# Kernel tuning notes

Measured on AMD Instinct MI355X. Metric: run time of the kernel, lower is better.

Reference implementation:

```python
import math
import jax, jax.numpy as jnp
from jax import lax
import numpy as np

D_MODEL = 1024
BATCH = 8
SEQ = 2048
DEPTH = 2
DEC_BATCH = 128
DEC_SEQ = 4

HEAD_DIM = 128
MIX_WIDTH = D_MODEL // 2
N_HEADS = MIX_WIDTH // HEAD_DIM
N_BRANCH = 3
CONV_W = 4
D_FF = 4 * D_MODEL
CHUNK = 64
EPS = 1e-6

_SPLIT_SIZES = [MIX_WIDTH] * 4 + [N_HEADS] * 2 \
    + [MIX_WIDTH] * 4 + [N_HEADS] * 2 \
    + [MIX_WIDTH] * 4 \
    + [D_MODEL] * N_BRANCH
IN_COLS = sum(_SPLIT_SIZES)


def rmsnorm(x, w):
    xf = x.astype(jnp.float32)
    y = xf * lax.rsqrt(jnp.mean(xf * xf, -1, keepdims=True) + EPS)
    return (y * w.astype(jnp.float32)).astype(x.dtype)


def head_rms(x):
    return x * lax.rsqrt(jnp.mean(x * x, -1, keepdims=True) + EPS)


def l2n(x):
    return x * lax.rsqrt(jnp.sum(x * x, -1, keepdims=True) + EPS)


def heads(x):
    b, t, _ = x.shape
    return x.reshape(b, t, N_HEADS, HEAD_DIM).transpose(0, 2, 1, 3)


def unheads(x):
    b, h, t, d = x.shape
    return x.transpose(0, 2, 1, 3).reshape(b, t, h * d)


def to_chunks(x, c):
    b, h, t = x.shape[:3]
    x = x.reshape(b, h, t // c, c, *x.shape[3:])
    return jnp.moveaxis(x, 2, 0)


def from_chunks(y):
    y = jnp.moveaxis(y, 0, 2)
    return y.reshape(y.shape[0], y.shape[1], -1, *y.shape[4:])


def split_cols(proj):
    idx = [int(i) for i in np.cumsum(_SPLIT_SIZES)[:-1]]
    return jnp.split(proj, idx, axis=-1)


def mlstm_scan(q, k, v, i_log, f_log, C0, n0, m0):
    t_len = q.shape[2]
    c = math.gcd(t_len, CHUNK)
    causal = jnp.tril(jnp.ones((c, c), bool))

    def step(carry, inp):
        C, n, m = carry
        qc, kc, vc, ic, fc = inp
        b = jnp.cumsum(fc, -1)
        a = b + m[..., None]
        D = b[..., :, None] - b[..., None, :] + ic[..., None, :]
        D = jnp.where(causal, D, -jnp.inf)
        mt = jnp.maximum(a, jnp.max(D, -1))
        P = jnp.einsum('bhtd,bhsd->bhts', qc, kc) * jnp.exp(D - mt[..., None])
        w_st = jnp.exp(a - mt)
        num = jnp.einsum('bhts,bhsv->bhtv', P, vc) + w_st[..., None] * jnp.einsum('bhtk,bhkv->bhtv', qc, C)
        den = jnp.sum(P, -1) + w_st * jnp.einsum('bhtk,bhk->bht', qc, n)
        h = num / jnp.maximum(jnp.abs(den), jnp.exp(-mt))[..., None]
        m_new = mt[..., -1]
        ws = jnp.exp(D[..., -1, :] - m_new[..., None])
        wc = jnp.exp(a[..., -1] - m_new)
        C_new = wc[..., None, None] * C + jnp.einsum('bhs,bhsk,bhsv->bhkv', ws, kc, vc)
        n_new = wc[..., None] * n + jnp.einsum('bhs,bhsk->bhk', ws, kc)
        return (C_new, n_new, m_new), h

    xs = tuple(to_chunks(z, c) for z in (q, k, v, i_log, f_log))
    (C, n, m), h = lax.scan(step, (C0, n0, m0), xs)
    return from_chunks(h), C, n, m


def gdn_scan(q, k, v, beta, logg, S0):
    t_len = q.shape[2]
    dv = v.shape[-1]
    c = math.gcd(t_len, CHUNK)
    incl = jnp.tril(jnp.ones((c, c), bool))
    strict = jnp.tril(jnp.ones((c, c), bool), -1)
    eye = jnp.eye(c, dtype=jnp.float32)

    def step(S, inp):
        qc, kc, vc, bc, gc = inp
        G = jnp.cumsum(gc, -1)
        decay = jnp.exp(jnp.where(incl, G[..., :, None] - G[..., None, :], -jnp.inf))
        kk = jnp.einsum('bhtd,bhsd->bhts', kc, kc)
        A = eye + jnp.where(strict, bc[..., :, None] * kk * decay, 0.0)
        rhs = jnp.concatenate([bc[..., None] * vc, (bc * jnp.exp(G))[..., None] * kc], -1)
        sol = lax.linalg.triangular_solve(A, rhs, left_side=True, lower=True, unit_diagonal=True)
        u, w = sol[..., :dv], sol[..., dv:]
        v_new = u - jnp.einsum('bhtk,bhkv->bhtv', w, S)
        qk = jnp.einsum('bhtd,bhsd->bhts', qc, kc) * decay
        o = jnp.einsum('bhtk,bhkv->bhtv', qc * jnp.exp(G)[..., None], S) \
            + jnp.einsum('bhts,bhsv->bhtv', qk, v_new)
        GL = G[..., -1]
        S_new = jnp.exp(GL)[..., None, None] * S \
            + jnp.einsum('bhsk,bhsv->bhkv', kc * jnp.exp(GL[..., None] - G)[..., None], v_new)
        return S_new, o

    xs = tuple(to_chunks(z, c) for z in (q, k, v, beta, logg))
    S, o = lax.scan(step, S0, xs)
    return from_chunks(o), S


def hgrn_scan(q, k, v, f_log, S0):
    t_len = q.shape[2]
    c = math.gcd(t_len, CHUNK)
    incl = jnp.tril(jnp.ones((c, c), bool))

    def step(S, inp):
        qc, kc, vc, fc = inp
        Bc = jnp.cumsum(fc, 2)
        diff = Bc[:, :, :, None, :] - Bc[:, :, None, :, :]
        diff = jnp.where(incl[..., None], diff, -jnp.inf)
        A = jnp.einsum('bhtk,bhsk,bhtsk->bhts', qc, kc, jnp.exp(diff))
        o = jnp.einsum('bhtk,bhkv->bhtv', qc * jnp.exp(Bc), S) + jnp.einsum('bhts,bhsv->bhtv', A, vc)
        BL = Bc[:, :, -1]
        S_new = jnp.exp(BL)[..., None] * S \
            + jnp.einsum('bhsk,bhsv->bhkv', kc * jnp.exp(BL[:, :, None] - Bc), vc)
        return S_new, o

    xs = tuple(to_chunks(z, c) for z in (q, k, v, f_log))
    S, o = lax.scan(step, S0, xs)
    return from_chunks(o), S


def mixer(xn, p, st):
    f32 = jnp.float32
    t_len = xn.shape[1]
    proj = jnp.einsum('btd,dc->btc', xn, p['w_in']).astype(f32)
    (ml_q, ml_k, ml_v, ml_o, ml_i, ml_f,
     gd_q, gd_k, gd_v, gd_z, gd_b, gd_a,
     hg_q, hg_f, hg_i, hg_g,
     gate_a, gate_b, gate_c) = split_cols(proj)
    C0, n0, m0, S0_gd, conv0, S0_hg = st

    i_log = jnp.swapaxes(ml_i + p['ml_i_bias'].astype(f32), 1, 2)
    f_log = jnp.swapaxes(jax.nn.log_sigmoid(ml_f + p['ml_f_bias'].astype(f32)), 1, 2)
    h, C1, n1, m1 = mlstm_scan(heads(ml_q), heads(ml_k) * HEAD_DIM ** -0.5, heads(ml_v),
                               i_log, f_log, C0.astype(f32), n0.astype(f32), m0.astype(f32))
    y_ml = unheads(head_rms(h)) * p['ml_norm_w'].astype(f32) * jax.nn.sigmoid(ml_o)

    qkv = jnp.concatenate([gd_q, gd_k, gd_v], -1)
    buf = jnp.concatenate([conv0.astype(f32), qkv], 1)
    cw = p['gd_conv_w'].astype(f32)
    conv = sum(buf[:, j:j + t_len] * cw[j] for j in range(CONV_W))
    conv = jax.nn.silu(conv)
    conv1 = buf[:, t_len:]
    cq, ck, cv = jnp.split(conv, 3, axis=-1)
    beta = jnp.swapaxes(jax.nn.sigmoid(gd_b), 1, 2)
    logg = jnp.swapaxes(-jnp.exp(p['gd_A_log'].astype(f32))
                        * jax.nn.softplus(gd_a + p['gd_dt_bias'].astype(f32)), 1, 2)
    o_gd, S1_gd = gdn_scan(l2n(heads(cq)) * HEAD_DIM ** -0.5, l2n(heads(ck)), heads(cv),
                           beta, logg, S0_gd.astype(f32))
    y_gd = unheads(head_rms(o_gd) * p['gd_norm_w'].astype(f32)) * jax.nn.silu(gd_z)

    lb = p['hg_lb'].astype(f32)
    g_f = lb + (1.0 - lb) * jax.nn.sigmoid(hg_f)
    k_hg = (1.0 - lb) * jax.nn.sigmoid(-hg_f)
    o_hg, S1_hg = hgrn_scan(heads(jax.nn.silu(hg_q)), heads(k_hg), heads(hg_i),
                            heads(jnp.log(g_f)), S0_hg.astype(f32))
    y_hg = rmsnorm(unheads(o_hg), p['hg_norm_w']) * jax.nn.silu(hg_g)

    ys = jnp.stack([y_ml, y_gd, y_hg], 2)
    br = jnp.einsum('btnw,nwd->btnd', ys, p['w_branch'].astype(f32))
    gates = jax.nn.sigmoid(jnp.stack([gate_a, gate_b, gate_c], 2))
    merged = jnp.sum(gates * br, 2).astype(xn.dtype)
    out = jnp.einsum('btd,de->bte', merged, p['w_out'])
    return out, (C1, n1, m1, S1_gd, conv1, S1_hg)


def run_group(x, states, params):
    new = [[] for _ in range(len(states))]
    for l in range(DEPTH):
        p = {name: arr[l] for name, arr in params.items()}
        mix, st = mixer(rmsnorm(x, p['norm1_w']), p, tuple(s[l] for s in states))
        x = x + mix
        xn = rmsnorm(x, p['norm2_w'])
        hid = jnp.square(jax.nn.relu(xn @ p['w_up']))
        x = x + hid @ p['w_down']
        for lst, s in zip(new, st):
            lst.append(s)
    return x, tuple(jnp.stack(s) for s in new)


def setup_inputs(seed: int = 0) -> dict:
    key = jax.random.key(seed)
    ks = iter(jax.random.split(key, 32))

    def nrm(shape, s):
        return jax.random.normal(next(ks), shape, jnp.float32) * s

    W, H, Dh, D = MIX_WIDTH, N_HEADS, HEAD_DIM, D_MODEL
    dt = jnp.exp(jax.random.uniform(next(ks), (DEPTH, H), jnp.float32, math.log(1e-3), math.log(1e-1)))
    inp = {}
    inp['x_prompt'] = nrm((BATCH, SEQ, D), 1.0)
    inp['x_sample'] = nrm((DEC_BATCH, DEC_SEQ, D), 1.0)
    inp['state_mlstm_C'] = nrm((DEPTH, DEC_BATCH, H, Dh, Dh), 0.3)
    inp['state_mlstm_n'] = nrm((DEPTH, DEC_BATCH, H, Dh), 0.3)
    inp['state_mlstm_m'] = nrm((DEPTH, DEC_BATCH, H), 1.0)
    inp['state_gdn_S'] = nrm((DEPTH, DEC_BATCH, H, Dh, Dh), 0.3)
    inp['state_gdn_conv'] = nrm((DEPTH, DEC_BATCH, CONV_W - 1, 3 * W), 1.0)
    inp['state_hgrn_S'] = nrm((DEPTH, DEC_BATCH, H, Dh, Dh), 0.5)
    inp['norm1_w'] = 1.0 + nrm((DEPTH, D), 0.1)
    inp['w_in'] = nrm((DEPTH, D, IN_COLS), D ** -0.5)
    inp['ml_i_bias'] = nrm((DEPTH, H), 0.1)
    inp['ml_f_bias'] = jnp.linspace(3.0, 6.0, H, dtype=jnp.float32) + nrm((DEPTH, H), 0.1)
    inp['ml_norm_w'] = 1.0 + nrm((DEPTH, W), 0.1)
    inp['gd_conv_w'] = nrm((DEPTH, CONV_W, 3 * W), 0.5)
    inp['gd_A_log'] = jnp.log(jax.random.uniform(next(ks), (DEPTH, H), jnp.float32, 1.0, 16.0))
    inp['gd_dt_bias'] = dt + jnp.log(-jnp.expm1(-dt))
    inp['gd_norm_w'] = 1.0 + nrm((DEPTH, Dh), 0.1)
    inp['hg_lb_logits'] = nrm((DEPTH, W), 0.5)
    inp['hg_norm_w'] = 1.0 + nrm((DEPTH, W), 0.1)
    inp['w_branch'] = nrm((DEPTH, N_BRANCH, W, D), W ** -0.5)
    inp['w_out'] = nrm((DEPTH, D, D), D ** -0.5)
    inp['norm2_w'] = 1.0 + nrm((DEPTH, D), 0.1)
    inp['w_up'] = nrm((DEPTH, D, D_FF), D ** -0.5)
    inp['w_down'] = nrm((DEPTH, D_FF, D), 0.5 * D_FF ** -0.5)
    inp['final_norm_w'] = 1.0 + nrm((D,), 0.1)
    return inp


def reference(x_prompt, x_sample, state_mlstm_C, state_mlstm_n, state_mlstm_m, state_gdn_S,
              state_gdn_conv, state_hgrn_S, norm1_w, w_in, ml_i_bias, ml_f_bias, ml_norm_w,
              gd_conv_w, gd_A_log, gd_dt_bias, gd_norm_w, hg_lb_logits, hg_norm_w, w_branch,
              w_out, norm2_w, w_up, w_down, final_norm_w):
    f32 = jnp.float32
    sm = jax.nn.softmax(hg_lb_logits.astype(f32), axis=0)
    hg_lb = jnp.cumsum(sm, axis=0) - sm[0:1]
    params = dict(norm1_w=norm1_w, w_in=w_in, ml_i_bias=ml_i_bias, ml_f_bias=ml_f_bias,
                  ml_norm_w=ml_norm_w, gd_conv_w=gd_conv_w, gd_A_log=gd_A_log,
                  gd_dt_bias=gd_dt_bias, gd_norm_w=gd_norm_w, hg_lb=hg_lb, hg_norm_w=hg_norm_w,
                  w_branch=w_branch, w_out=w_out, norm2_w=norm2_w, w_up=w_up, w_down=w_down)

    bp = x_prompt.shape[0]
    zero_states = (jnp.zeros((DEPTH, bp, N_HEADS, HEAD_DIM, HEAD_DIM), f32),
                   jnp.zeros((DEPTH, bp, N_HEADS, HEAD_DIM), f32),
# ... rest of the reference not shown
```

## Files before the change

### kernel.hip

```cpp
#include <hip/hip_runtime.h>
#include <hip/hip_cooperative_groups.h>
#include <cstdio>
namespace cg = cooperative_groups;

typedef unsigned short u16;
using bf16x8 = __attribute__((ext_vector_type(8))) short;
using f32x4 = __attribute__((ext_vector_type(4))) float;
typedef float v2f __attribute__((ext_vector_type(2)));

#define DEVI __device__ __forceinline__

constexpr int D = 1024;
constexpr int MP = 16384, MS = 512, M = MP + MS;
constexpr int NPROJ = 6144, NPROJ_PAD = 6272;
constexpr int INC = 9232;
constexpr int DFF = 4096;
constexpr int NTHREADS = 512;
constexpr int LDS_BYTES = 132 * 1024;
constexpr int LDX = 1088, LDH = 4160, LDY = 1600, LDW1 = 1088, LDWB = 576, LDWD = 4160;

constexpr size_t OFF_Y = 0;
constexpr size_t OFF_P_MC = (size_t)M * D;
constexpr size_t OFF_P_MN = OFF_P_MC + 2ull * 8 * 4 * 128 * 128;
constexpr size_t OFF_P_MM = OFF_P_MN + 2ull * 8 * 4 * 128;
// ... 143 lines not shown
    float* xr = x + (size_t)m * D;
    float4 v[4];
    float ss = 0.f;
#pragma unroll
    for (int i = 0; i < 4; ++i) {
      v[i] = ((const float4*)xr)[lane + 64 * i];
      ss += v[i].x * v[i].x + v[i].y * v[i].y + v[i].z * v[i].z + v[i].w * v[i].w;
    }
    ss = wave_sum(ss);
    const float rstd = rsqrtf(ss * (1.f / 1024.f) + 1e-6f);
#pragma unroll
    for (int i = 0; i < 4; ++i) {
      const float4 wv = ((const float4*)w)[lane + 64 * i];
      float4 o;
      o.x = v[i].x * rstd * wv.x; o.y = v[i].y * rstd * wv.y; o.z = v[i].z * rstd * wv.z; o.w = v[i].w * rstd * wv.w;
      ((float4*)xr)[lane + 64 * i] = o;
    }
  }
}

constexpr int LDS_S = 64;

struct GemmOp { const u16* A; const u16* B; int lda, ldb, K, koff; };

DEVI bool tile_map(int it, int vcu, int MT, int NT, int& mt, int& nt) {
  const int G = gridDim.x;
  const int t = it * G + vcu;
  if (t >= MT * NT) return false;
  constexpr int GM = 4;
  const int gsize = GM * NT;
  const int g = t / gsize, tl = t - g * gsize;
  int gsz = MT - g * GM;
  if (gsz > GM) gsz = GM;
  mt = g * GM + (tl % gsz);
  nt = tl / gsz;
  return true;
}
DEVI int koff_of(int mt, int nt) { return (nt & 7) + 2 * (mt & 3); }

template <int WMT, int WNT>
DEVI void zero_acc(f32x4 (&acc)[WMT][WNT]) {
#pragma unroll
  for (int i = 0; i < WMT; ++i)
#pragma unroll
    for (int j = 0; j < WNT; ++j) acc[i][j] = f32x4{0.f, 0.f, 0.f, 0.f};
}

#define PF_PARAMS uint4 &pa0, uint4 &pa1, uint4 &pa2, uint4 &pa3, uint4 &pb0, uint4 &pb1, uint4 &qa0, uint4 &qa1, uint4 &qa2, uint4 &qa3, uint4 &qb0, uint4 &qb1
#define PF_ARGS pa0, pa1, pa2, pa3, pb0, pb1, qa0, qa1, qa2, qa3, qb0, qb1
#define PF_DECL uint4 pa0 = uint4{0, 0, 0, 0}, pa1 = pa0, pa2 = pa0, pa3 = pa0, pb0 = pa0, pb1 = pa0, qa0 = pa0, qa1 = pa0, qa2 = pa0, qa3 = pa0, qb0 = pa0, qb1 = pa0
template <int WMT, int WNT>
DEVI void gemm_core(const GemmOp cur, const GemmOp nxt, bool primed, PF_PARAMS, f32x4 (&acc)[WMT][WNT], u16* smem) {
  constexpr int BM = 64 * WMT, BN = 32 * WNT;
  constexpr int ACH = BM * 8 / NTHREADS, BCH = BN * 8 / NTHREADS;
  static_assert(BCH == 2 && (ACH == 2 || ACH == 4), "chunk counts");
  u16* sA = smem;
  u16* sB = smem + 2 * BM * LDS_S;
  const int tid = otid(), lane = tid & 63, w = tid >> 6, wm = w >> 1, wn = w & 1;
  const int fr = lane & 15, fq = lane >> 4;
  const int crow = tid >> 3, ckc = tid & 7;
  const int wsw = (ckc ^ (crow & 7)) * 8;
  const int rsw0 = (fq ^ (fr & 7)) * 8;
  const u16* Ag = cur.A + (size_t)crow * cur.lda + ckc * 8;
  const u16* Bg = cur.B + (size_t)crow * cur.ldb + ckc * 8;
  const int nk = cur.K >> 6, km = nk - 1, kmn = (nxt.K >> 6) - 1;
#define GLOADX(S, AP, BP, LA, LB, KO)                                                 \
  do {                                                                                \
    S##a0 = *(const uint4*)((AP) + (KO));                                           \
    S##a1 = *(const uint4*)((AP) + (size_t)64 * (LA) + (KO));                       \
    if (ACH == 4) {                                                                   \
      S##a2 = *(const uint4*)((AP) + (size_t)128 * (LA) + (KO));                    \
      S##a3 = *(const uint4*)((AP) + (size_t)192 * (LA) + (KO));                    \
    }                                                                                 \
    S##b0 = *(const uint4*)((BP) + (KO));                                           \
    S##b1 = *(const uint4*)((BP) + (size_t)64 * (LB) + (KO));                       \
  } while (0)
#define GLOADC(S, T) GLOADX(S, Ag, Bg, cur.lda, cur.ldb, ((((T) + cur.koff) & km) * 64))
#define GLOADN(S, T) GLOADX(S, An, Bn, nxt.lda, nxt.ldb, ((((T) + nxt.koff) & kmn) * 64))
#define SSTORE(S, NB)                                                                 \
  do {                                                                                \
    u16* dA = sA + ((NB) * BM + crow) * LDS_S + wsw;                                  \
    u16* dB = sB + ((NB) * BN + crow) * LDS_S + wsw;                                  \
    *(uint4*)(dA) = S##a0;                                                          \
    *(uint4*)(dA + 64 * LDS_S) = S##a1;                                             \
    if (ACH == 4) {                                                                   \
      *(uint4*)(dA + 128 * LDS_S) = S##a2;                                          \
      *(uint4*)(dA + 192 * LDS_S) = S##a3;                                          \
    }                                                                                 \
    *(uint4*)(dB) = S##b0;                                                          \
    *(uint4*)(dB + 64 * LDS_S) = S##b1;                                             \
  } while (0)
#define LOADFR(BUF)                                                                   \
  do {                                                                                \
    const u16* cA = sA + ((BUF) * BM + wm * 16 * WMT + fr) * LDS_S;                   \
    const u16* cB = sB + ((BUF) * BN + wn * 16 * WNT + fr) * LDS_S;                   \
    _Pragma("unroll") for (int ks = 0; ks < 2; ++ks) {                                \
      const int so = rsw0 ^ (ks * 32);                                                \
      _Pragma("unroll") for (int i = 0; i < WMT; ++i) af[ks][i] = *(const bf16x8*)(cA + i * 16 * LDS_S + so);  \
      _Pragma("unroll") for (int j = 0; j < WNT; ++j) bfr[ks][j] = *(const bf16x8*)(cB + j * 16 * LDS_S + so); \
    }                                                                                 \
  } while (0)
#define MFMAS()                                                                       \
  do {                                                                                \
    _Pragma("unroll") for (int ks = 0; ks < 2; ++ks)                                  \
      _Pragma("unroll") for (int i = 0; i < WMT; ++i)                                 \
        _Pragma("unroll") for (int j = 0; j < WNT; ++j)                               \
          acc[i][j] = __builtin_amdgcn_mfma_f32_16x16x32_bf16(bfr[ks][j], af[ks][i], acc[i][j], 0, 0, 0);  \
  } while (0)
#define HALF(BUF, SS, LOADSTMT)                                                       \
  do {                                                                                \
    LOADFR(BUF);                                                                      \
    __builtin_amdgcn_sched_barrier(0);                                                \
    SSTORE(SS, (BUF) ^ 1);                                                            \
    LOADSTMT;                                                                         \
    __builtin_amdgcn_sched_barrier(0);                                                \
    MFMAS();                                                                          \
    __builtin_amdgcn_sched_barrier(0);                                                \
    __syncthreads();                                                                  \
  } while (0)
  bf16x8 af[2][WMT], bfr[2][WNT];
  if (!primed) {
    GLOADC(p, 0);
    SSTORE(p, 0);
    __builtin_amdgcn_sched_barrier(0);
    GLOADC(q, 1);
    __builtin_amdgcn_sched_barrier(0);
    GLOADC(p, 2);
    __builtin_amdgcn_sched_barrier(0);
    __syncthreads();
  }
#pragma unroll 1
  for (int kt = 0; kt + 4 < nk; kt += 2) {
    HALF(0, q, GLOADC(q, kt + 3));
    HALF(1, p, GLOADC(p, kt + 4));
  }
  HALF(0, q, GLOADC(q, nk - 1));
  const u16* An = nxt.A + (size_t)crow * nxt.lda + ckc * 8;
  const u16* Bn = nxt.B + (size_t)crow * nxt.ldb + ckc * 8;
  HALF(1, p, GLOADN(p, 0));
  HALF(0, q, GLOADN(q, 1));
  HALF(1, p, GLOADN(p, 2));
#undef GLOADX
#undef GLOADC
#undef GLOADN
#undef SSTORE
#undef LOADFR
#undef MFMAS
#undef HALF
}

#define PFB_PARAMS uint4 &pa0, uint4 &pa1, uint4 &pa2, uint4 &pa3, uint4 &pb0, uint4 &pb1, uint4 &pb2, uint4 &pb3
#define PFB_ARGS pa0, pa1, pa2, pa3, pb0, pb1, pb2, pb3
#define PFB_DECL uint4 pa0 = uint4{0, 0, 0, 0}, pa1 = pa0, pa2 = pa0, pa3 = pa0, pb0 = pa0, pb1 = pa0, pb2 = pa0, pb3 = pa0
DEVI void gemm_core_big(const GemmOp cur, const GemmOp nxt, bool primed, PFB_PARAMS, f32x4 (&acc)[4][8], u16* smem) {
  u16* sA = smem;
  u16* sB = smem + 2 * 256 * LDS_S;
  const int tid = otid(), lane = tid & 63, w = tid >> 6, wm = w >> 1, wn = w & 1;
  const int fr = lane & 15, fq = lane >> 4;
  const int crow = tid >> 3, ckc = tid & 7;
  const int wsw = (ckc ^ (crow & 7)) * 8;
  const int rsw0 = (fq ^ (fr & 7)) * 8;
  const u16* Ag = cur.A + (size_t)crow * cur.lda + ckc * 8;
  const u16* Bg = cur.B + (size_t)crow * cur.ldb + ckc * 8;
  const int nk = cur.K >> 6, km = nk - 1, kmn = (nxt.K >> 6) - 1;
#define BGLOADX(AP, BP, LA, LB, KO)                                                   \
  do {                                                                                \
    pa0 = *(const uint4*)((AP) + (KO));                                             \
    pa1 = *(const uint4*)((AP) + (size_t)64 * (LA) + (KO));                         \
    pa2 = *(const uint4*)((AP) + (size_t)128 * (LA) + (KO));                        \
    pa3 = *(const uint4*)((AP) + (size_t)192 * (LA) + (KO));                        \
    pb0 = *(const uint4*)((BP) + (KO));                                             \
    pb1 = *(const uint4*)((BP) + (size_t)64 * (LB) + (KO));                         \
    pb2 = *(const uint4*)((BP) + (size_t)128 * (LB) + (KO));                        \
    pb3 = *(const uint4*)((BP) + (size_t)192 * (LB) + (KO));                        \
  } while (0)
#define BGLOADC(T) BGLOADX(Ag, Bg, cur.lda, cur.ldb, ((((T) + cur.koff) & km) * 64))
#define BGLOADN(T) BGLOADX(An, Bn, nxt.lda, nxt.ldb, ((((T) + nxt.koff) & kmn) * 64))
#define BSSTORE(NB)                                                                   \
  do {                                                                                \
    u16* dA = sA + ((NB) * 256 + crow) * LDS_S + wsw;                                 \
    u16* dB = sB + ((NB) * 256 + crow) * LDS_S + wsw;                                 \
    *(uint4*)(dA) = pa0;                                                            \
    *(uint4*)(dA + 64 * LDS_S) = pa1;                                               \
    *(uint4*)(dA + 128 * LDS_S) = pa2;                                              \
    *(uint4*)(dA + 192 * LDS_S) = pa3;                                              \
    *(uint4*)(dB) = pb0;                                                            \
    *(uint4*)(dB + 64 * LDS_S) = pb1;                                               \
    *(uint4*)(dB + 128 * LDS_S) = pb2;                                              \
    *(uint4*)(dB + 192 * LDS_S) = pb3;                                              \
  } while (0)
#define BLOADFR(BUF, KS)                                                              \
  do {                                                                                \
    const u16* cA = sA + ((BUF) * 256 + wm * 64 + fr) * LDS_S + (rsw0 ^ ((KS) * 32)); \
    const u16* cB = sB + ((BUF) * 256 + wn * 128 + fr) * LDS_S + (rsw0 ^ ((KS) * 32)); \
    _Pragma("unroll") for (int i = 0; i < 4; ++i) af[i] = *(const bf16x8*)(cA + i * 16 * LDS_S);  \
    _Pragma("unroll") for (int j = 0; j < 4; ++j) bfr[j] = *(const bf16x8*)(cB + j * 16 * LDS_S); \
  } while (0)
#define BLOADB2(BUF, KS)                                                              \
  do {                                                                                \
    const u16* cB = sB + ((BUF) * 256 + wn * 128 + 64 + fr) * LDS_S + (rsw0 ^ ((KS) * 32)); \
    _Pragma("unroll") for (int j = 0; j < 4; ++j) bfr[j] = *(const bf16x8*)(cB + j * 16 * LDS_S); \
  } while (0)
#define BMFMAS(JO)                                                                    \
  do {                                                                                \
    _Pragma("unroll") for (int i = 0; i < 4; ++i)                                     \
      _Pragma("unroll") for (int j = 0; j < 4; ++j)                                   \
        acc[i][(JO) + j] = __builtin_amdgcn_mfma_f32_16x16x32_bf16(bfr[j], af[i], acc[i][(JO) + j], 0, 0, 0);  \
  } while (0)
#define BHALF(BUF, LOADSTMT)                                                          \
  do {                                                                                \
    BLOADFR(BUF, 0);                                                                  \
    __builtin_amdgcn_sched_barrier(0);                                                \
    BSSTORE((BUF) ^ 1);                                                               \
    LOADSTMT;                                                                         \
    __builtin_amdgcn_sched_barrier(0);                                                \
    BMFMAS(0);                                                                        \
    __builtin_amdgcn_sched_barrier(0);                                                \
    BLOADB2(BUF, 0);                                                                  \
    __builtin_amdgcn_sched_barrier(0);                                                \
    BMFMAS(4);                                                                        \
    __builtin_amdgcn_sched_barrier(0);                                                \
    BLOADFR(BUF, 1);                                                                  \
    __builtin_amdgcn_sched_barrier(0);                                                \
    BMFMAS(0);                                                                        \
    __builtin_amdgcn_sched_barrier(0);                                                \
    BLOADB2(BUF, 1);                                                                  \
    __builtin_amdgcn_sched_barrier(0);                                                \
    BMFMAS(4);                                                                        \
    __builtin_amdgcn_sched_barrier(0);                                                \
    __syncthreads();                                                                  \
  } while (0)
  bf16x8 af[4], bfr[4];
  if (!primed) {
    BGLOADC(0);
    BSSTORE(0);
    __builtin_amdgcn_sched_barrier(0);
    BGLOADC(1);
    __builtin_amdgcn_sched_barrier(0);
    __syncthreads();
  }
#pragma unroll 1
  for (int kt = 0; kt + 2 < nk; kt += 2) {
    BHALF(0, BGLOADC(kt + 2));
    BHALF(1, BGLOADC(kt + 3));
  }
  const u16* An = nxt.A + (size_t)crow * nxt.lda + ckc * 8;
  const u16* Bn = nxt.B + (size_t)crow * nxt.ldb + ckc * 8;
  BHALF(0, BGLOADN(0));
  BHALF(1, BGLOADN(1));
#undef BGLOADX
#undef BGLOADC
#undef BGLOADN
#undef BSSTORE
#undef BLOADFR
#undef BLOADB2
#undef BMFMAS
#undef BHALF
}

DEVI void phase_proj(const Params& p, int l, int vcu, u16* smem) {
  const u16* xn = (const u16*)(p.ws + WS_XN);
  const u16* wt = (const u16*)(p.ws + WS_WT_IN) + (size_t)l * NPROJ_PAD * LDW1;
  u16* proj = (u16*)(p.ws + WS_PROJ);
  float* small = (float*)(p.ws + WS_SMALL);
  constexpr int NT = 25, MT = M / 256;
  PFB_DECL;
  int mt, nt;
  bool have = tile_map(0, vcu, MT, NT, mt, nt);
  for (int it = 0; have; ++it) {
    const int m0 = mt * 256, n0 = nt * 256;
    const GemmOp cur{xn + (size_t)m0 * LDX, wt + (size_t)n0 * LDW1, LDX, LDW1, 1024, koff_of(mt, nt)};
    int mtn, ntn;
    const bool haven = tile_map(it + 1, vcu, MT, NT, mtn, ntn);
    GemmOp nxt = cur;
    if (haven) { nxt.A = xn + (size_t)(mtn * 256) * LDX; nxt.B = wt + (size_t)(ntn * 256) * LDW1; nxt.koff = koff_of(mtn, ntn); }
    f32x4 acc[4][8];
    zero_acc(acc);
    gemm_core_big(cur, nxt, it > 0, PFB_ARGS, acc, smem);
    const int tid_ = otid(); const int lane = tid_ & 63, w = tid_ >> 6, wm = w >> 1, wn = w & 1, fr = lane & 15, fq = lane >> 4;
#pragma unroll
    for (int i = 0; i < 4; ++i)
#pragma unroll
      for (int j = 0; j < 8; ++j) {
        const int m = m0 + wm * 64 + i * 16 + fr, n = n0 + wn * 128 + j * 16 + fq * 4;
        if (n < NPROJ) {
          uint2 o;
          o.x = pk2(acc[i][j][0], acc[i][j][1]);
          o.y = pk2(acc[i][j][2], acc[i][j][3]);
          *(uint2*)(proj + (size_t)m * NPROJ + n) = o;
        } else if (n < NPROJ + 16) {
          *(float4*)(small + (size_t)m * 16 + (n - NPROJ)) = float4{acc[i][j][0], acc[i][j][1], acc[i][j][2], acc[i][j][3]};
        }
      }
    have = haven; mt = mtn; nt = ntn;
  }
}

DEVI void phase_up(const Params& p, int l, int vcu, u16* smem) {
  const u16* xn = (const u16*)(p.ws + WS_XN);
  const u16* wt = (const u16*)(p.ws + WS_WT_UP) + (size_t)l * 4096 * LDW1;
  u16* hid = (u16*)(p.ws + WS_PROJ);
  constexpr int NT = DFF / 256, MT = M / 256;
  PFB_DECL;
  int mt, nt;
  bool have = tile_map(0, vcu, MT, NT, mt, nt);
  for (int it = 0; have; ++it) {
    const int m0 = mt * 256, n0 = nt * 256;
    const GemmOp cur{xn + (size_t)m0 * LDX, wt + (size_t)n0 * LDW1, LDX, LDW1, 1024, koff_of(mt, nt)};
    int mtn, ntn;
    const bool haven = tile_map(it + 1, vcu, MT, NT, mtn, ntn);
    GemmOp nxt = cur;
    if (haven) { nxt.A = xn + (size_t)(mtn * 256) * LDX; nxt.B = wt + (size_t)(ntn * 256) * LDW1; nxt.koff = koff_of(mtn, ntn); }
    f32x4 acc[4][8];
    zero_acc(acc);
    gemm_core_big(cur, nxt, it > 0, PFB_ARGS, acc, smem);
    const int tid_ = otid(); const int lane = tid_ & 63, w = tid_ >> 6, wm = w >> 1, wn = w & 1, fr = lane & 15, fq = lane >> 4;
#pragma unroll
    for (int i = 0; i < 4; ++i)
#pragma unroll
      for (int j = 0; j < 8; ++j) {
        const int m = m0 + wm * 64 + i * 16 + fr, n = n0 + wn * 128 + j * 16 + fq * 4;
        float r0 = fmaxf(acc[i][j][0], 0.f), r1 = fmaxf(acc[i][j][1], 0.f), r2 = fmaxf(acc[i][j][2], 0.f), r3 = fmaxf(acc[i][j][3], 0.f);
        uint2 o;
        o.x = pk2(r0 * r0, r1 * r1);
        o.y = pk2(r2 * r2, r3 * r3);
        *(uint2*)(hid + (size_t)m * LDH + n) = o;
      }
    have = haven; mt = mtn; nt = ntn;
  }
}

DEVI void phase_merge(const Params& p, int l, int vcu, u16* smem) {
  const u16* xn = (const u16*)(p.ws + WS_XN);
  const u16* y = (const u16*)(p.ws + WS_OBUF);
  const u16* wg = (const u16*)(p.ws + WS_WT_GATE) + (size_t)l * 3072 * LDW1;
  const u16* wb = (const u16*)(p.ws + WS_WT_BR) + (size_t)l * 3 * 1024 * LDWB;
  u16* merged = (u16*)(p.ws + WS_CONV);
  const int tid_ = otid(); const int lane = tid_ & 63, w = tid_ >> 6, wm = w >> 1, wn = w & 1, fr = lane & 15, fq = lane >> 4;
  constexpr int NT = D / 128, MT = M / 128;
  PF_DECL;
  int mt, nt;
  bool have = tile_map(0, vcu, MT, NT, mt, nt);
  for (int it = 0; have; ++it) {
    const int m0 = mt * 128, n0 = nt * 128;
    const int ko = koff_of(mt, nt);
    int mtn, ntn;
    const bool haven = tile_map(it + 1, vcu, MT, NT, mtn, ntn);
    f32x4 accM[2][4];
    zero_acc(accM);
#pragma unroll 1
    for (int b = 0; b < 3; ++b) {
      f32x4 accG[2][4], accB[2][4];
      zero_acc(accG);
      const GemmOp gate{xn + (size_t)m0 * LDX, wg + ((size_t)b * 1024 + n0) * LDW1, LDX, LDW1, 1024, ko};
      const GemmOp br{y + (size_t)m0 * LDY + b * 512, wb + ((size_t)b * 1024 + n0) * LDWB, LDY, LDWB, 512, ko};
      GemmOp after = gate;
      if (b < 2) {
        after.B = wg + ((size_t)(b + 1) * 1024 + n0) * LDW1;
      } else if (haven) {
        after.A = xn + (size_t)(mtn * 128) * LDX;
        after.B = wg + (size_t)(ntn * 128) * LDW1;
        after.koff = koff_of(mtn, ntn);
      }
      gemm_core<2, 4>(gate, br, (it > 0) || (b > 0), PF_ARGS, accG, smem);
      unsigned gpk[2][4][2];
#pragma unroll
      for (int i = 0; i < 2; ++i)
#pragma unroll
        for (int j = 0; j < 4; ++j) {
          gpk[i][j][0] = pk2(sigm(accG[i][j][0]), sigm(accG[i][j][1]));
          gpk[i][j][1] = pk2(sigm(accG[i][j][2]), sigm(accG[i][j][3]));
        }
      zero_acc(accB);
      gemm_core<2, 4>(br, after, true, PF_ARGS, accB, smem);
#pragma unroll
      for (int i = 0; i < 2; ++i)
#pragma unroll
        for (int j = 0; j < 4; ++j) {
          accM[i][j][0] += bflo(gpk[i][j][0]) * accB[i][j][0];
          accM[i][j][1] += bfhi(gpk[i][j][0]) * accB[i][j][1];
          accM[i][j][2] += bflo(gpk[i][j][1]) * accB[i][j][2];
          accM[i][j][3] += bfhi(gpk[i][j][1]) * accB[i][j][3];
        }
    }
#pragma unroll
    for (int i = 0; i < 2; ++i)
#pragma unroll
      for (int j = 0; j < 4; ++j) {
        const int m = m0 + wm * 32 + i * 16 + fr, n = n0 + wn * 64 + j * 16 + fq * 4;
        uint2 o;
        o.x = pk2(accM[i][j][0], accM[i][j][1]);
        o.y = pk2(accM[i][j][2], accM[i][j][3]);
        *(uint2*)(merged + (size_t)m * LDX + n) = o;
      }
    have = haven; mt = mtn; nt = ntn;
  }
}

DEVI void phase_resid(const u16* A, int lda, int K, const u16* wt, int ldb, const float* xin_p, const float* xin_s, float* xout, int vcu, u16* smem) {
  for (int t = vcu; t < 256; t += gridDim.x) {
    PFB_DECL;
    int mt, nt;
    tile_map(0, t, 64, 4, mt, nt);
    const int m0 = mt * 256, n0 = nt * 256;
    const GemmOp cur{A + (size_t)m0 * lda, wt + (size_t)n0 * ldb, lda, ldb, K, koff_of(mt, nt)};
    f32x4 acc[4][8];
    zero_acc(acc);
    gemm_core_big(cur, cur, false, PFB_ARGS, acc, smem);
    const int tid_ = otid(); const int lane = tid_ & 63, w = tid_ >> 6, wm = w >> 1, wn = w & 1, fr = lane & 15, fq = lane >> 4;
#pragma unroll
    for (int i = 0; i < 4; ++i)
#pragma unroll
      for (int j = 0; j < 8; ++j) {
        const int m = m0 + wm * 64 + i * 16 + fr, n = n0 + wn * 128 + j * 16 + fq * 4;
        const float4 xv = *(const float4*)(xin_p + (size_t)m * D + n);
        float4 o;
        o.x = xv.x + acc[i][j][0]; o.y = xv.y + acc[i][j][1]; o.z = xv.z + acc[i][j][2]; o.w = xv.w + acc[i][j][3];
        *(float4*)(xout + (size_t)m * D + n) = o;
        if ((j & 1) == 1) __builtin_amdgcn_sched_barrier(0);
      }
  }
  {
    PF_DECL;
    bool first = true;
    for (int t = vcu; t < 32; t += gridDim.x) {
      const int mt = (MP / 128) + (t >> 3), nt = t & 7;
      const int m0 = mt * 128, n0 = nt * 128;
      const GemmOp cur{A + (size_t)m0 * lda, wt + (size_t)n0 * ldb, lda, ldb, K, koff_of(mt, nt)};
      f32x4 acc[2][4];
      zero_acc(acc);
      gemm_core<2, 4>(cur, cur, !first, PF_ARGS, acc, smem);
      const int tid_ = otid(); const int lane = tid_ & 63, w = tid_ >> 6, wm = w >> 1, wn = w & 1, fr = lane & 15, fq = lane >> 4;
      first = false;
#pragma unroll
      for (int i = 0; i < 2; ++i)
#pragma unroll
        for (int j = 0; j < 4; ++j) {
          const int m = m0 + wm * 32 + i * 16 + fr, n = n0 + wn * 64 + j * 16 + fq * 4;
          const float4 xv = *(const float4*)(xin_s + (size_t)(m - MP) * D + n);
          float4 o;
          o.x = xv.x + acc[i][j][0]; o.y = xv.y + acc[i][j][1]; o.z = xv.z + acc[i][j][2]; o.w = xv.w + acc[i][j][3];
          *(float4*)(xout + (size_t)m * D + n) = o;
        }
    }
  }
}

DEVI void unpack8(const uint4 u, float (&f)[8]) {
  f[0] = bflo(u.x); f[1] = bfhi(u.x); f[2] = bflo(u.y); f[3] = bfhi(u.y);
  f[4] = bflo(u.z); f[5] = bfhi(u.z); f[6] = bflo(u.w); f[7] = bfhi(u.w);
}
DEVI uint4 pack8(const float (&f)[8]) {
  uint4 r;
  r.x = pk2(f[0], f[1]); r.y = pk2(f[2], f[3]); r.z = pk2(f[4], f[5]); r.w = pk2(f[6], f[7]);
  return r;
}
DEVI void load8f(const float* p, float (&f)[8]) {
  const float4 a = *(const float4*)p, b = *(const float4*)(p + 4);
  f[0] = a.x; f[1] = a.y; f[2] = a.z; f[3] = a.w; f[4] = b.x; f[5] = b.y; f[6] = b.z; f[7] = b.w;
}
DEVI void phase_prep(const Params& p, int l) {
  const int tid_ = otid(); const int lane = tid_ & 63, gw = blockIdx.x * 8 + (tid_ >> 6), nw = gridDim.x * 8;
  u16* proj = (u16*)(p.ws + WS_PROJ);
  u16* conv = (u16*)(p.ws + WS_CONV);
  const float* small = (const float*)(p.ws + WS_SMALL);
  float* gates = (float*)(p.ws + WS_GATES);
  constexpr int NTASK = (M / 4) * 6;
  for (int task = gw; task < NTASK; task += nw) {
    const int tg = task / 6, k = task - tg * 6;
    const int m0 = tg * 4;
    const bool samp = m0 >= MP;
    int b, t0;
    if (!samp) { b = m0 >> 11; t0 = m0 & 2047; } else { b = (m0 - MP) >> 2; t0 = 0; }
    if (k < 3) {
      const int pp = k;
      const int ch = pp * 512 + lane * 8;
      const u16* src = proj + 2048 + ch;
      float r[7][8], cw[4][8];
#pragma unroll
      for (int j = 0; j < 7; ++j) {
        const int t = t0 - 3 + j;
        if (t >= 0) {
          unpack8(*(const uint4*)(src + (size_t)(m0 - 3 + j) * NPROJ), r[j]);
        } else if (samp) {
          load8f(p.st_gconv + ((size_t)(l * 128 + b) * 3 + j) * 1536 + ch, r[j]);
        } else {
#pragma unroll
          for (int c = 0; c < 8; ++c) r[j][c] = 0.f;
        }
      }
#pragma unroll
      for (int j = 0; j < 4; ++j) load8f(p.gd_conv_w + (size_t)(l * 4 + j) * 1536 + ch, cw[j]);
#pragma unroll
      for (int tt = 0; tt < 4; ++tt) {
        float a[8];
        float ss = 0.f;
#pragma unroll
        for (int c = 0; c < 8; ++c) {
          float sx = 0.f;
#pragma unroll
          for (int j = 0; j < 4; ++j) sx += cw[j][c] * r[tt + j][c];
          a[c] = silu(sx);
          ss += a[c] * a[c];
        }
        if (pp < 2) {
          ss = row16_sum(ss);
          float sc = rsqrtf(ss + 1e-6f);
          if (pp == 0) sc *= 0.08838834764831845f;
#pragma unroll
          for (int c = 0; c < 8; ++c) a[c] *= sc;
        }
        *(uint4*)(conv + (size_t)(m0 + tt) * 1536 + ch) = pack8(a);
      }
      const bool last = samp || (t0 == 2044);
      if (last) {
        float* co = p.out + (samp ? OFF_S_GC + (size_t)(l * 128 + b) * 3 * 1536 : OFF_P_GC + (size_t)(l * 8 + b) * 3 * 1536) + ch;
#pragma unroll
        for (int j = 0; j < 3; ++j) {
          *(float4*)(co + j * 1536) = float4{r[4 + j][0], r[4 + j][1], r[4 + j][2], r[4 + j][3]};
          *(float4*)(co + j * 1536 + 4) = float4{r[4 + j][4], r[4 + j][5], r[4 + j][6], r[4 + j][7]};
        }
      }
    } else if (k < 5) {
      const int part = k - 3;
      const int wch = lane * 8;
      u16* col = proj + 4096 + part * 512 + wch;
      float lb[8];
#pragma unroll
      for (int c = 0; c < 8; ++c) lb[c] = 0.f;
      if (part == 1 && l == 1) {
        float l0[8], l1[8];
        load8f(p.hg_lb_logits + wch, l0);
        load8f(p.hg_lb_logits + 512 + wch, l1);
#pragma unroll
        for (int c = 0; c < 8; ++c) lb[c] = sigm(l1[c] - l0[c]);
      }
      uint4 u[4];
#pragma unroll
      for (int tt = 0; tt < 4; ++tt) u[tt] = *(const uint4*)(col + (size_t)(m0 + tt) * NPROJ);
#pragma unroll
      for (int tt = 0; tt < 4; ++tt) {
        float f[8];
        unpack8(u[tt], f);
#pragma unroll
        for (int c = 0; c < 8; ++c) f[c] = (part == 0) ? silu(f[c]) : (1.f - lb[c]) * sigm(-f[c]);
        *(uint4*)(col + (size_t)(m0 + tt) * NPROJ) = pack8(f);
      }
    } else {
      const int tt = lane >> 4, g = lane & 15, hh = g & 3;
// ... 496 lines not shown
```

Before: 3.684 ms.

## Use 256x128 big-GEMM tiles for prompt rows in merge phase

Templates the big GEMM core on B-tile width so it can run 256x128 tiles, and uses it for the prompt rows of the gated branch-merge phase. Sample rows go through the old 128x128 path in a separate routine. The accumulator for the merge is kept packed in bf16 to save registers, at the cost of extra rounding across the three branch sums. The aim is better A-tile reuse and fewer tiles per CU, in exchange for more register pressure and a possible load-balance change.

```diff
diff --git a/kernel.hip b/kernel.hip
--- a/kernel.hip
+++ b/kernel.hip
@@ -319,7 +319,9 @@
 #define PFB_PARAMS uint4 &pa0, uint4 &pa1, uint4 &pa2, uint4 &pa3, uint4 &pb0, uint4 &pb1, uint4 &pb2, uint4 &pb3
 #define PFB_ARGS pa0, pa1, pa2, pa3, pb0, pb1, pb2, pb3
 #define PFB_DECL uint4 pa0 = uint4{0, 0, 0, 0}, pa1 = pa0, pa2 = pa0, pa3 = pa0, pb0 = pa0, pb1 = pa0, pb2 = pa0, pb3 = pa0
-DEVI void gemm_core_big(const GemmOp cur, const GemmOp nxt, bool primed, PFB_PARAMS, f32x4 (&acc)[4][8], u16* smem) {
+template <int NBH>
+DEVI void gemm_core_bigT(const GemmOp cur, const GemmOp nxt, bool primed, PFB_PARAMS, f32x4 (&acc)[4][4 * NBH], u16* smem) {
+  constexpr int BNT = 128 * NBH;
   u16* sA = smem;
   u16* sB = smem + 2 * 256 * LDS_S;
   const int tid = otid(), lane = tid & 63, w = tid >> 6, wm = w >> 1, wn = w & 1;
@@ -338,34 +340,38 @@
     pa3 = *(const uint4*)((AP) + (size_t)192 * (LA) + (KO));                        \
     pb0 = *(const uint4*)((BP) + (KO));                                             \
     pb1 = *(const uint4*)((BP) + (size_t)64 * (LB) + (KO));                         \
-    pb2 = *(const uint4*)((BP) + (size_t)128 * (LB) + (KO));                        \
-    pb3 = *(const uint4*)((BP) + (size_t)192 * (LB) + (KO));                        \
+    if (NBH == 2) {                                                                   \
+      pb2 = *(const uint4*)((BP) + (size_t)128 * (LB) + (KO));                      \
+      pb3 = *(const uint4*)((BP) + (size_t)192 * (LB) + (KO));                      \
+    }                                                                                 \
   } while (0)
 #define BGLOADC(T) BGLOADX(Ag, Bg, cur.lda, cur.ldb, ((((T) + cur.koff) & km) * 64))
 #define BGLOADN(T) BGLOADX(An, Bn, nxt.lda, nxt.ldb, ((((T) + nxt.koff) & kmn) * 64))
 #define BSSTORE(NB)                                                                   \
   do {                                                                                \
     u16* dA = sA + ((NB) * 256 + crow) * LDS_S + wsw;                                 \
-    u16* dB = sB + ((NB) * 256 + crow) * LDS_S + wsw;                                 \
+    u16* dB = sB + ((NB) * BNT + crow) * LDS_S + wsw;                                 \
     *(uint4*)(dA) = pa0;                                                            \
     *(uint4*)(dA + 64 * LDS_S) = pa1;                                               \
     *(uint4*)(dA + 128 * LDS_S) = pa2;                                              \
     *(uint4*)(dA + 192 * LDS_S) = pa3;                                              \
     *(uint4*)(dB) = pb0;                                                            \
     *(uint4*)(dB + 64 * LDS_S) = pb1;                                               \
-    *(uint4*)(dB + 128 * LDS_S) = pb2;                                              \
-    *(uint4*)(dB + 192 * LDS_S) = pb3;                                              \
+    if (NBH == 2) {                                                                   \
+      *(uint4*)(dB + 128 * LDS_S) = pb2;                                            \
+      *(uint4*)(dB + 192 * LDS_S) = pb3;                                            \
+    }                                                                                 \
   } while (0)
 #define BLOADFR(BUF, KS)                                                              \
   do {                                                                                \
     const u16* cA = sA + ((BUF) * 256 + wm * 64 + fr) * LDS_S + (rsw0 ^ ((KS) * 32)); \
-    const u16* cB = sB + ((BUF) * 256 + wn * 128 + fr) * LDS_S + (rsw0 ^ ((KS) * 32)); \
+    const u16* cB = sB + ((BUF) * BNT + wn * (64 * NBH) + fr) * LDS_S + (rsw0 ^ ((KS) * 32)); \
     _Pragma("unroll") for (int i = 0; i < 4; ++i) af[i] = *(const bf16x8*)(cA + i * 16 * LDS_S);  \
     _Pragma("unroll") for (int j = 0; j < 4; ++j) bfr[j] = *(const bf16x8*)(cB + j * 16 * LDS_S); \
   } while (0)
 #define BLOADB2(BUF, KS)                                                              \
   do {                                                                                \
-    const u16* cB = sB + ((BUF) * 256 + wn * 128 + 64 + fr) * LDS_S + (rsw0 ^ ((KS) * 32)); \
+    const u16* cB = sB + ((BUF) * BNT + wn * (64 * NBH) + 64 + fr) * LDS_S + (rsw0 ^ ((KS) * 32)); \
     _Pragma("unroll") for (int j = 0; j < 4; ++j) bfr[j] = *(const bf16x8*)(cB + j * 16 * LDS_S); \
   } while (0)
 #define BMFMAS(JO)                                                                    \
@@ -383,18 +389,22 @@
     __builtin_amdgcn_sched_barrier(0);                                                \
     BMFMAS(0);                                                                        \
     __builtin_amdgcn_sched_barrier(0);                                                \
-    BLOADB2(BUF, 0);                                                                  \
-    __builtin_amdgcn_sched_barrier(0);                                                \
-    BMFMAS(4);                                                                        \
-    __builtin_amdgcn_sched_barrier(0);                                                \
+    if (NBH == 2) {                                                                   \
+      BLOADB2(BUF, 0);                                                                \
+      __builtin_amdgcn_sched_barrier(0);                                              \
+      BMFMAS(4 * (NBH - 1));                                                          \
+      __builtin_amdgcn_sched_barrier(0);                                              \
+    }                                                                                 \
     BLOADFR(BUF, 1);                                                                  \
     __builtin_amdgcn_sched_barrier(0);                                                \
     BMFMAS(0);                                                                        \
     __builtin_amdgcn_sched_barrier(0);                                                \
-    BLOADB2(BUF, 1);                                                                  \
-    __builtin_amdgcn_sched_barrier(0);                                                \
-    BMFMAS(4);                                                                        \
-    __builtin_amdgcn_sched_barrier(0);                                                \
+    if (NBH == 2) {                                                                   \
+      BLOADB2(BUF, 1);                                                                \
+      __builtin_amdgcn_sched_barrier(0);                                              \
+      BMFMAS(4 * (NBH - 1));                                                          \
+      __builtin_amdgcn_sched_barrier(0);                                              \
+    }                                                                                 \
     __syncthreads();                                                                  \
   } while (0)
   bf16x8 af[4], bfr[4];
@@ -423,6 +433,9 @@
 #undef BLOADB2
 #undef BMFMAS
 #undef BHALF
+}
+DEVI void gemm_core_big(const GemmOp cur, const GemmOp nxt, bool primed, PFB_PARAMS, f32x4 (&acc)[4][8], u16* smem) {
+  gemm_core_bigT<2>(cur, nxt, primed, PFB_ARGS, acc, smem);
 }
 
 DEVI void phase_proj(const Params& p, int l, int vcu, u16* smem) {
@@ -497,19 +510,19 @@
   }
 }
 
-DEVI void phase_merge(const Params& p, int l, int vcu, u16* smem) {
+DEVI void merge_sample_rows(const Params& p, int l, int vcu, u16* smem) {
   const u16* xn = (const u16*)(p.ws + WS_XN);
   const u16* y = (const u16*)(p.ws + WS_OBUF);
   const u16* wg = (const u16*)(p.ws + WS_WT_GATE) + (size_t)l * 3072 * LDW1;
   const u16* wb = (const u16*)(p.ws + WS_WT_BR) + (size_t)l * 3 * 1024 * LDWB;
   u16* merged = (u16*)(p.ws + WS_CONV);
   const int tid_ = otid(); const int lane = tid_ & 63, w = tid_ >> 6, wm = w >> 1, wn = w & 1, fr = lane & 15, fq = lane >> 4;
-  constexpr int NT = D / 128, MT = M / 128;
+  constexpr int NT = D / 128, MT = MS / 128;
   PF_DECL;
   int mt, nt;
   bool have = tile_map(0, vcu, MT, NT, mt, nt);
   for (int it = 0; have; ++it) {
-    const int m0 = mt * 128, n0 = nt * 128;
+    const int m0 = MP + mt * 128, n0 = nt * 128;
     const int ko = koff_of(mt, nt);
     int mtn, ntn;
     const bool haven = tile_map(it + 1, vcu, MT, NT, mtn, ntn);
@@ -525,7 +538,7 @@
       if (b < 2) {
         after.B = wg + ((size_t)(b + 1) * 1024 + n0) * LDW1;
       } else if (haven) {
-        after.A = xn + (size_t)(mtn * 128) * LDX;
+        after.A = xn + (size_t)(MP + mtn * 128) * LDX;
         after.B = wg + (size_t)(ntn * 128) * LDW1;
         after.koff = koff_of(mtn, ntn);
       }
@@ -562,6 +575,79 @@
       }
     have = haven; mt = mtn; nt = ntn;
   }
+}
+
+DEVI void phase_merge(const Params& p, int l, int vcu, u16* smem) {
+  const u16* xn = (const u16*)(p.ws + WS_XN);
+  const u16* y = (const u16*)(p.ws + WS_OBUF);
+  const u16* wg = (const u16*)(p.ws + WS_WT_GATE) + (size_t)l * 3072 * LDW1;
+  const u16* wb = (const u16*)(p.ws + WS_WT_BR) + (size_t)l * 3 * 1024 * LDWB;
+  u16* merged = (u16*)(p.ws + WS_CONV);
+  constexpr int NT = D / 128, MT = MP / 256;
+  PFB_DECL;
+  int mt, nt;
+  bool have = tile_map(0, vcu, MT, NT, mt, nt);
+  for (int it = 0; have; ++it) {
+    const int m0 = mt * 256, n0 = nt * 128;
+    const int ko = koff_of(mt, nt);
+    int mtn, ntn;
+    const bool haven = tile_map(it + 1, vcu, MT, NT, mtn, ntn);
+    unsigned mpk[4][4][2];
+#pragma unroll
+    for (int i = 0; i < 4; ++i)
+#pragma unroll
+      for (int j = 0; j < 4; ++j) { mpk[i][j][0] = 0u; mpk[i][j][1] = 0u; }
+#pragma unroll 1
+    for (int b = 0; b < 3; ++b) {
+      const GemmOp gate{xn + (size_t)m0 * LDX, wg + ((size_t)b * 1024 + n0) * LDW1, LDX, LDW1, 1024, ko};
+      const GemmOp br{y + (size_t)m0 * LDY + b * 512, wb + ((size_t)b * 1024 + n0) * LDWB, LDY, LDWB, 512, ko};
+      GemmOp after = gate;
+      if (b < 2) {
+        after.B = wg + ((size_t)(b + 1) * 1024 + n0) * LDW1;
+      } else if (haven) {
+        after.A = xn + (size_t)(mtn * 256) * LDX;
+        after.B = wg + (size_t)(ntn * 128) * LDW1;
+        after.koff = koff_of(mtn, ntn);
+      }
+      unsigned gpk[4][4][2];
+      {
+        f32x4 accG[4][4];
+        zero_acc(accG);
+        gemm_core_bigT<1>(gate, br, (it > 0) || (b > 0), PFB_ARGS, accG, smem);
+#pragma unroll
+        for (int i = 0; i < 4; ++i)
+#pragma unroll
+          for (int j = 0; j < 4; ++j) {
+            gpk[i][j][0] = pk2(sigm(accG[i][j][0]), sigm(accG[i][j][1]));
+            gpk[i][j][1] = pk2(sigm(accG[i][j][2]), sigm(accG[i][j][3]));
+            asm volatile("" : "+v"(gpk[i][j][0]), "+v"(gpk[i][j][1]));
+          }
+      }
+      {
+        f32x4 accB[4][4];
+        zero_acc(accB);
+        gemm_core_bigT<1>(br, after, true, PFB_ARGS, accB, smem);
+#pragma unroll
+        for (int i = 0; i < 4; ++i)
+#pragma unroll
+          for (int j = 0; j < 4; ++j) {
+            mpk[i][j][0] = pk2(bflo(mpk[i][j][0]) + bflo(gpk[i][j][0]) * accB[i][j][0], bfhi(mpk[i][j][0]) + bfhi(gpk[i][j][0]) * accB[i][j][1]);
+            mpk[i][j][1] = pk2(bflo(mpk[i][j][1]) + bflo(gpk[i][j][1]) * accB[i][j][2], bfhi(mpk[i][j][1]) + bfhi(gpk[i][j][1]) * accB[i][j][3]);
+            asm volatile("" : "+v"(mpk[i][j][0]), "+v"(mpk[i][j][1]));
+          }
+      }
+    }
+    const int tid_ = otid(); const int lane = tid_ & 63, w = tid_ >> 6, wm = w >> 1, wn = w & 1, fr = lane & 15, fq = lane >> 4;
+#pragma unroll
+    for (int i = 0; i < 4; ++i)
+#pragma unroll
+      for (int j = 0; j < 4; ++j) {
+        const int m = m0 + wm * 64 + i * 16 + fr, n = n0 + wn * 64 + j * 16 + fq * 4;
+        *(uint2*)(merged + (size_t)m * LDX + n) = uint2{mpk[i][j][0], mpk[i][j][1]};
+      }
+    have = haven; mt = mtn; nt = ntn;
+  }
+  merge_sample_rows(p, l, vcu, smem);
 }
 
 DEVI void phase_resid(const u16* A, int lda, int K, const u16* wt, int ldb, const float* xin_p, const float* xin_s, float* xout, int vcu, u16* smem) {
```

After: 3.665 ms. About the same (-0.5%).
